# Kernel tuning notes

Hardware: AMD Instinct MI355X
Metric: run time of the kernel (lower is better)

## Reference

```python
import math
import jax
import jax.numpy as jnp
from jax import lax

D_MODEL = 2048
BATCH = 2
SEQ = 8192
DEPTH = 4

GRID_W = 64
CTX_LEN = 256
A_HEADS = 8
A_HEAD_DIM = 128
A_WIDTH = A_HEADS * A_HEAD_DIM
B_HEADS = 8
B_HEAD_DIM = 128
B_WIDTH = B_HEADS * B_HEAD_DIM
SHORT_CONV = 4
CHUNK = 64
RNN_WIDTH = D_MODEL
RNN_BLOCKS = 8
RNN_BLOCK = RNN_WIDTH // RNN_BLOCKS
RNN_CONV = 4
RG_C = 8.0
FFN_HIDDEN = ((8 * D_MODEL + 3 * 256 - 1) // (3 * 256)) * 256
N_EVEN = (DEPTH + 1) // 2
N_ODD = DEPTH // 2
DN_ALPHA = (2 * DEPTH) ** 0.25
DN_BETA = (8 * DEPTH) ** -0.25
EPS = 1e-6
EVEN_SPLIT_SIZES = (A_WIDTH, A_WIDTH, A_WIDTH, A_WIDTH, A_WIDTH, B_WIDTH, B_WIDTH, B_WIDTH, B_WIDTH, 2 * B_HEADS, 2 * B_HEADS)
EVEN_IN = 5 * A_WIDTH + 4 * B_WIDTH + 4 * B_HEADS


def _layer_norm(x, g, b):
    xf = x.astype(jnp.float32)
    mu = jnp.mean(xf, axis=-1, keepdims=True)
    var = jnp.mean(jnp.square(xf - mu), axis=-1, keepdims=True)
    return ((xf - mu) * lax.rsqrt(var + EPS) * g + b).astype(x.dtype)


def _rms_heads(o, w):
    of = o.astype(jnp.float32)
    of = of * lax.rsqrt(jnp.mean(jnp.square(of), axis=-1, keepdims=True) + EPS)
    return (of.reshape(o.shape[:2] + (-1,)) * w).astype(o.dtype)


def _l2norm(t):
    tf = t.astype(jnp.float32)
    return (tf * lax.rsqrt(jnp.sum(jnp.square(tf), axis=-1, keepdims=True) + EPS)).astype(t.dtype)


def _dwconv(x, w):
    k_w = w.shape[0]
    t_len = x.shape[1]
    left = k_w // 2
    xp = jnp.pad(x, ((0, 0), (left, k_w - 1 - left), (0, 0)))
    out = xp[:, 0:t_len] * w[0]
    for k in range(1, k_w):
        out = out + xp[:, k:k + t_len] * w[k]
    return out


def _split_cols(p, sizes):
    out, start = [], 0
    for s in sizes:
        out.append(p[..., start:start + s])
        start += s
    return out


def _to_chunks(t):
    bsz, t_len = t.shape[:2]
    t = t.reshape((bsz, t_len // CHUNK, CHUNK) + t.shape[2:])
    return jnp.swapaxes(jnp.moveaxis(t, 1, 0), 2, 3)


def _from_chunks(o):
    o = jnp.moveaxis(jnp.swapaxes(o, 2, 3), 0, 1)
    return o.reshape((o.shape[0], -1) + o.shape[3:])


def _hgrn2_scan(q, k, log_f, v, s0):
    dt = v.dtype
    q, k, log_f, v = (_to_chunks(t.astype(jnp.float32)) for t in (q, k, log_f, v))
    g_cum = jnp.cumsum(log_f, axis=-2)
    causal = jnp.tril(jnp.ones((CHUNK, CHUNK), dtype=bool))

    def step(s, inp):
        qc, kc, gc, vc = inp
        diff = gc[..., :, None, :] - gc[..., None, :, :]
        decay = jnp.exp(jnp.where(causal[:, :, None], diff, -jnp.inf))
        scores = jnp.einsum('bhtc,bhsc,bhtsc->bhts', qc, kc, decay)
        o = jnp.einsum('bhtc,bhcv->bhtv', qc * jnp.exp(gc), s) + jnp.einsum('bhts,bhsv->bhtv', scores, vc)
        g_last = gc[..., -1:, :]
        s = jnp.exp(g_last[..., 0, :])[..., None] * s + jnp.einsum('bhsc,bhsv->bhcv', kc * jnp.exp(g_last - gc), vc)
        return s, o

    s_final, o = lax.scan(step, s0, (q, k, g_cum, v))
    return _from_chunks(o).astype(dt), s_final


def _gdn_scan(q, k, v, g, beta, s0):
    dt = v.dtype
    dv = v.shape[-1]
    q, k, v, g, beta = (_to_chunks(t.astype(jnp.float32)) for t in (q, k, v, g, beta))
    g_cum = jnp.cumsum(g, axis=-1)
    causal = jnp.tril(jnp.ones((CHUNK, CHUNK), dtype=bool))
    strict = jnp.tril(jnp.ones((CHUNK, CHUNK), dtype=bool), -1)
    decay = jnp.exp(jnp.where(causal, g_cum[..., :, None] - g_cum[..., None, :], -jnp.inf))
    kb = k * beta[..., None]
    a_mat = jnp.where(strict, jnp.einsum('nbhtd,nbhsd->nbhts', kb, k) * decay, 0.0)
    rhs = jnp.concatenate([v * beta[..., None], kb * jnp.exp(g_cum)[..., None]], axis=-1)
    sol = lax.linalg.triangular_solve(jnp.eye(CHUNK, dtype=jnp.float32) + a_mat, rhs, left_side=True, lower=True)
    u, w = sol[..., :dv], sol[..., dv:]
    attn = jnp.einsum('nbhtd,nbhsd->nbhts', q, k) * decay

    def step(s, inp):
        qc, kc, gc, uc, wc, ac = inp
        v_new = uc - jnp.einsum('bhtc,bhcv->bhtv', wc, s)
        o = jnp.einsum('bhtc,bhcv->bhtv', qc * jnp.exp(gc)[..., None], s) + jnp.einsum('bhts,bhsv->bhtv', ac, v_new)
        g_last = gc[..., -1:]
        s = jnp.exp(g_last)[..., None] * s + jnp.einsum('bhsc,bhsv->bhcv', kc * jnp.exp(g_last - gc)[..., None], v_new)
        return s, o

    s_final, o = lax.scan(step, s0, (q, k, g_cum, u, w, attn))
    return _from_chunks(o).astype(dt), s_final


def _linear_scan(log_a, b, h0):
    dt = b.dtype
    a = jnp.exp(log_a.astype(jnp.float32))
    b = b.astype(jnp.float32)
    b = b.at[:, 0].add(a[:, 0] * h0)

    def combine(left, right):
        return left[0] * right[0], right[0] * left[1] + right[1]

    _, h = lax.associative_scan(combine, (a, b), axis=1)
    return h.astype(dt), h[:, -1]


def _bidir(scan_fn, ctx_fwd, ctx_bwd, lat_fwd, lat_bwd, s0):
    rev = lambda args: tuple(jnp.flip(t, axis=1) for t in args)
    oc_f, sc_f = scan_fn(*ctx_fwd, s0)
    ol_f, _ = scan_fn(*lat_fwd, sc_f)
    oc_b, sc_b = scan_fn(*rev(ctx_bwd), s0)
    ol_b, _ = scan_fn(*rev(lat_bwd), sc_b)
    return oc_f + jnp.flip(oc_b, axis=1), ol_f + jnp.flip(ol_b, axis=1)


def _even_prep(h, w_in, conv_w, a_log, dt_bias, lb):
    bsz, t_len = h.shape[:2]
    heads = lambda t, n: t.reshape(bsz, t_len, n, -1)
    aq, ai, af_fwd, af_bwd, ag, bq, bk, bv, bz, ba, bb = _split_cols(h @ w_in, EVEN_SPLIT_SIZES)
    a_q = heads(jax.nn.silu(aq), A_HEADS) * A_HEAD_DIM ** -0.5
    a_v = heads(ai, A_HEADS)
    hgrn = []
    for f_pre in (af_fwd, af_bwd):
        log_f = heads(jnp.log(lb + (1.0 - lb) * jax.nn.sigmoid(f_pre)), A_HEADS)
        hgrn.append((a_q, -jnp.expm1(log_f), log_f, a_v))
    qkv = jax.nn.silu(_dwconv(jnp.concatenate([bq, bk, bv], axis=-1), conv_w))
    bq, bk, bv = jnp.split(qkv, 3, axis=-1)
    b_q = _l2norm(heads(bq, B_HEADS)) * B_HEAD_DIM ** -0.5
    b_k = _l2norm(heads(bk, B_HEADS))
    b_v = heads(bv, B_HEADS)
    g = -jnp.exp(a_log) * jax.nn.softplus(ba.reshape(bsz, t_len, 2, B_HEADS) + dt_bias)
    beta = jax.nn.sigmoid(bb.reshape(bsz, t_len, 2, B_HEADS))
    gdn = [(b_q, b_k, b_v, g[:, :, d], beta[:, :, d]) for d in range(2)]
    return hgrn, gdn, ag, bz


def _even_mixer(hx, hc, w_in, conv_w, a_log, dt_bias, lb, norm_a, norm_b, w_out, need_ctx):
    bsz = hx.shape[0]
    hgrn_x, gdn_x, ag_x, bz_x = _even_prep(hx, w_in, conv_w, a_log, dt_bias, lb)
    hgrn_c, gdn_c, ag_c, bz_c = _even_prep(hc, w_in, conv_w, a_log, dt_bias, lb)
    s0_a = jnp.zeros((bsz, A_HEADS, A_HEAD_DIM, A_HEAD_DIM), jnp.float32)
    s0_b = jnp.zeros((bsz, B_HEADS, B_HEAD_DIM, B_HEAD_DIM), jnp.float32)
    oa_c, oa_x = _bidir(_hgrn2_scan, hgrn_c[0], hgrn_c[1], hgrn_x[0], hgrn_x[1], s0_a)
    ob_c, ob_x = _bidir(_gdn_scan, gdn_c[0], gdn_c[1], gdn_x[0], gdn_x[1], s0_b)

    def merge(oa, ob, ag, bz):
        ya = _rms_heads(oa, norm_a) * jax.nn.silu(ag)
        yb = _rms_heads(ob, norm_b) * jax.nn.silu(bz)
        return jnp.concatenate([ya, yb], axis=-1) @ w_out

    yx = merge(oa_x, ob_x, ag_x, bz_x)
    yc = merge(oa_c, ob_c, ag_c, bz_c) if need_ctx else None
    return yx, yc


def _odd_prep(h, w_in, conv_w, conv_b, gate_w, gate_b, lam):
    bsz, t_len = h.shape[:2]
    y_br, x_br = jnp.split(h @ w_in, 2, axis=-1)
    xc = _dwconv(x_br, conv_w) + conv_b
    gates = jnp.einsum('btnk,dgnkj->dgbtnj', xc.reshape(bsz, t_len, RNN_BLOCKS, RNN_BLOCK), gate_w)
    gates = gates.reshape(2, 2, bsz, t_len, RNN_WIDTH) + gate_b[:, :, None, None, :]
    r = jax.nn.sigmoid(gates[:, 0])
    i = jax.nn.sigmoid(gates[:, 1])
    log_a = -RG_C * r * jax.nn.softplus(-lam)[:, None, None, :]
    b = jnp.sqrt(-jnp.expm1(2.0 * log_a)) * (i * xc)
    return jax.nn.gelu(y_br), [(log_a[d], b[d]) for d in range(2)]


def _odd_mixer(hx, hc, w_in, conv_w, conv_b, gate_w, gate_b, lam, w_out, need_ctx):
    bsz, n_tok = hx.shape[:2]
    rows = n_tok // GRID_W
    hx_col = hx.reshape(bsz, rows, GRID_W, -1).transpose(0, 2, 1, 3).reshape(bsz, n_tok, -1)
    gx, dx = _odd_prep(hx_col, w_in, conv_w, conv_b, gate_w, gate_b, lam)
    gc, dc = _odd_prep(hc, w_in, conv_w, conv_b, gate_w, gate_b, lam)
    h0 = jnp.zeros((bsz, RNN_WIDTH), jnp.float32)
    rc, rx = _bidir(_linear_scan, dc[0], dc[1], dx[0], dx[1], h0)
    yx = ((gx * rx) @ w_out).reshape(bsz, GRID_W, rows, -1).transpose(0, 2, 1, 3).reshape(bsz, n_tok, -1)
    yc = (gc * rc) @ w_out if need_ctx else None
    return yx, yc


def _ffn(h, w_gu, w_down):
    gte, up = jnp.split(h @ w_gu, 2, axis=-1)
    return (jax.nn.silu(gte) * up) @ w_down


def _modulation(cond, w, b):
    return jnp.split(jax.nn.silu(cond) @ w + b, 6, axis=-1)


def setup_inputs(seed: int = 0) -> dict:
    key = jax.random.key(seed)
    ks = jax.random.split(key, 32)
    f32 = jnp.float32
    nrm = lambda i, shape, s: jax.random.normal(ks[i], shape, f32) * s
    a_log = jnp.log(jax.random.uniform(ks[20], (N_EVEN, 2, B_HEADS), f32, 1.0, 16.0))
    dt = jnp.exp(jax.random.uniform(ks[21], (N_EVEN, 2, B_HEADS), f32, math.log(1e-3), math.log(1e-1)))
    dt_bias = dt + jnp.log(-jnp.expm1(-dt))
    a_pow = jax.random.uniform(ks[22], (N_ODD, 2, RNN_WIDTH), f32, 0.9, 0.999) ** (1.0 / RG_C)
    lam = jnp.log(a_pow) - jnp.log1p(-a_pow)
# ... rest of the reference not shown
```

## Files before the change

kernel.hip:

```cpp
#include <hip/hip_runtime.h>
#include <cstdio>
#include <cstdint>
#ifndef MK_ONE_LAUNCH
#define MK_ONE_LAUNCH 1
#endif
namespace pg8 {
#define PG8_LAS __attribute__((address_space(3)))
typedef unsigned short bf16_t;
typedef short bf16x8 __attribute__((ext_vector_type(8)));
typedef float f32x4 __attribute__((ext_vector_type(4)));
typedef unsigned u32x4 __attribute__((ext_vector_type(4)));
typedef unsigned u32x2 __attribute__((ext_vector_type(2)));
constexpr int BM = 256, BK = 64, HALF = 128, HTB = HALF * BK * 2  , STAGE_BYTES = 8 * HTB, NXCD = 8, WGM = 8;
__host__ __device__ __forceinline__ int lds_byte(int r, int c) { const int st = (r >> 4) * 2 + (c >> 5), rr = r & 15, cc = c & 31, ob = rr * 64 + cc * 2; return st * 1024 + (ob ^ (((ob >> 9) & 1) << 5)); }
__host__ __device__ __forceinline__ void stage_rc(int b, int& R, int& C) { const int st = b / 1024, sb = b % 1024, swz = sb ^ (((sb >> 9) & 1) << 5); R = (st >> 1) * 16 + swz / 64; C = (st & 1) * 32 + (swz % 64) / 2; }
__host__ __device__ __forceinline__ int perm32(int rho) { const int n = rho >> 4, i = rho & 15; return 8 * (i >> 2) + 4 * n + (i & 3); }

struct Unit { int pm, pn, ka; };
struct Gemm { const bf16_t* A; const bf16_t* Bt; int M, N, K, lda, ldb; };

struct StaticOrder {
    int nM, nN, nwg, G, c;
    __host__ __device__ void init(int M, int N, int G_, int c_) { nM = M / BM; nN = N / BM; nwg = nM * nN; G = G_; c = c_; }
    __host__ __device__ bool next(int i, Unit& u) const {
        const long L = (long)i * G + c; if (L >= nwg) return false;
        int wgid = (int)L; { const int q = nwg / NXCD, r = nwg % NXCD, xcd = wgid % NXCD, off = wgid / NXCD; wgid = (xcd < r ? xcd * (q + 1) : r * (q + 1) + (xcd - r) * q) + off; }
        const int nig = WGM * nN, gid = wgid / nig, fm = gid * WGM, gsz = (nM - fm) < WGM ? (nM - fm) : WGM;
        u.pm = fm + ((wgid % nig) % gsz); u.pn = (wgid % nig) / gsz; u.ka = 0; return true;
    }
    __device__ __forceinline__ void a_ready(const Unit&) const {}
    __device__ __forceinline__ void done(const Unit&) const {}
};
struct GateOrder {
    int nM, nwg, G, c;
    __host__ __device__ void init(int M, int G_, int c_) { nM = M / BM; nwg = nM * 32; G = G_; c = c_; }
    __host__ __device__ bool next(int i, Unit& u) const {
        const long L = (long)i * G + c; if (L >= nwg) return false;
        const int l = (int)L, pn4 = l & 3, pm = (l >> 2) % nM, nb = (l >> 2) / nM;
        u.pm = pm; u.pn = nb * 4 + pn4; u.ka = nb * 256; return true;
    }
    __device__ __forceinline__ void a_ready(const Unit&) const {}
    __device__ __forceinline__ void done(const Unit&) const {}
};
typedef float f32x2c __attribute__((ext_vector_type(2))); typedef __bf16 bf16x2c __attribute__((ext_vector_type(2)));
__device__ __forceinline__ unsigned cvt_pk_bf16(float lo, float hi) { const f32x2c v = {lo, hi}; return __builtin_bit_cast(unsigned, __builtin_convertvector(v, bf16x2c)); }
template <class Epi, class Sched, bool ALIGN_EPI = false, bool SP2 = false>
__device__ __forceinline__ void gemm_phase(PG8_LAS unsigned char* lds, const Gemm g, const Sched& S, const Epi& E) {
    int tid = threadIdx.x; asm volatile("" : "+v"(tid)); const int wid = __builtin_amdgcn_readfirstlane(tid >> 6), lane = tid & 63, wr = wid >> 2, wc = wid & 3, fr = lane & 15, fq = lane >> 4;
    int nt = g.K / BK; asm volatile("" : "+s"(nt));
    unsigned voffA[2], voffB[2];
#pragma unroll
    for (int i = 0; i < 2; ++i) { int R, C; stage_rc(tid * 16 + i * 8192, R, C); const int Rb = Epi::PERM ? ((R & ~31) + perm32(R & 31)) : R;
        voffA[i] = (unsigned)(R * g.lda + C) * 2u; voffB[i] = (unsigned)(Rb * g.ldb + C) * 2u; }
    const size_t kstep = (size_t)(BK * 2);
    const size_t hstepA = (size_t)HALF * g.lda * 2, hstepB = (size_t)HALF * g.ldb * 2;
    const size_t tstepA = 2 * hstepA, tstepB = 2 * hstepB;
    const unsigned ldsw = (unsigned)wid * 1024u;
    const int aoff = lds_byte(wr * 64 + fr, fq * 8), boff = lds_byte(wc * 32 + fr, fq * 8);
#define PG8_SA(b, h) (((b) * 2 + (h)) * HTB)
#define PG8_SB(b, h) ((4 + (b) * 2 + (h)) * HTB)
#define PG8_STAGE(bufoff, gbase, voff) do { _Pragma("unroll") for (int _i = 0; _i < 2; ++_i) \
        __builtin_amdgcn_global_load_lds((const unsigned*)((const char*)(gbase) + (voff)[_i]), (PG8_LAS unsigned*)(lds + (bufoff) + ldsw + _i * 8192), 16, 0, 0); } while (0)
#define PG8_LDA(dst, b, h) do { _Pragma("unroll") for (int m = 0; m < 4; ++m) _Pragma("unroll") for (int k = 0; k < 2; ++k) dst[m][k] = *(const PG8_LAS bf16x8*)(lds + PG8_SA(b, h) + aoff + m * 2048 + k * 1024); } while (0)
#define PG8_LDB(dst, b, h) do { _Pragma("unroll") for (int n = 0; n < 2; ++n) _Pragma("unroll") for (int k = 0; k < 2; ++k) dst[n][k] = *(const PG8_LAS bf16x8*)(lds + PG8_SB(b, h) + boff + n * 2048 + k * 1024); } while (0)
#define PG8_MMA(ai, bj, At, Bt) do { __builtin_amdgcn_s_setprio(1); _Pragma("unroll") for (int m = 0; m < 4; ++m) _Pragma("unroll") for (int n = 0; n < 2; ++n) _Pragma("unroll") for (int k = 0; k < 2; ++k) \
        acc[ai][bj][m][n] = __builtin_amdgcn_mfma_f32_16x16x32_bf16(Bt[n][k], At[m][k], acc[ai][bj][m][n], 0, 0, 0); __builtin_amdgcn_s_setprio(0); } while (0)
#define PG8_WAIT_V(n) asm volatile("s_waitcnt vmcnt(" #n ")" ::: "memory")
#define PG8_WAIT_L(n) asm volatile("s_waitcnt lgkmcnt(" #n ")" ::: "memory")
#define PG8_BAR __builtin_amdgcn_s_barrier()
#define PG8_SCHED __builtin_amdgcn_sched_barrier(0)
    Unit cur, nxt; int ui = 0;
    if (!S.next(0, cur)) return;
    f32x4 acc[2][2][4][2];
#pragma unroll
    for (int a = 0; a < 2; ++a)
#pragma unroll
        for (int b = 0; b < 2; ++b)
#pragma unroll
            for (int m = 0; m < 4; ++m)
#pragma unroll
                for (int n = 0; n < 2; ++n) acc[a][b][m][n] = (f32x4){0.f, 0.f, 0.f, 0.f};
    bf16x8 At[4][2], B0[2][2], B1[2][2];
    const char* cA = (const char*)g.A + (size_t)cur.pm * tstepA + (size_t)cur.ka * 2; const char* cB = (const char*)g.Bt + (size_t)cur.pn * tstepB;
    S.a_ready(cur);
    if constexpr (SP2) {
        PG8_STAGE(PG8_SB(0, 0), cB, voffB); PG8_STAGE(PG8_SB(0, 1), cB + hstepB, voffB); PG8_STAGE(PG8_SA(0, 0), cA, voffA); PG8_STAGE(PG8_SA(0, 1), cA + hstepA, voffA);
        if (wr == 1) PG8_BAR;
        PG8_WAIT_V(2); PG8_BAR;
        PG8_STAGE(PG8_SB(1, 0), cB + kstep, voffB); PG8_STAGE(PG8_SA(1, 0), cA + kstep, voffA); PG8_STAGE(PG8_SB(1, 1), cB + hstepB + kstep, voffB);
        PG8_WAIT_V(6); PG8_BAR;
    } else {
        PG8_STAGE(PG8_SB(0, 0), cB, voffB); PG8_STAGE(PG8_SA(0, 0), cA, voffA); PG8_STAGE(PG8_SB(0, 1), cB + hstepB, voffB); PG8_STAGE(PG8_SA(0, 1), cA + hstepA, voffA);
        if (wr == 1) PG8_BAR;
        PG8_WAIT_V(4); PG8_BAR;
        PG8_STAGE(PG8_SB(1, 0), cB + kstep, voffB); PG8_STAGE(PG8_SA(1, 0), cA + kstep, voffA); PG8_STAGE(PG8_SB(1, 1), cB + hstepB + kstep, voffB);
        PG8_WAIT_V(6); PG8_BAR;
    }
    for (;;) {
        const bool has_next = S.next(ui + 1, nxt);
        const char* nA = has_next ? (const char*)g.A + (size_t)nxt.pm * tstepA + (size_t)nxt.ka * 2 : cA; const char* nB = has_next ? (const char*)g.Bt + (size_t)nxt.pn * tstepB : cB;
        for (int t = 0; t < nt; t += 2) {
            const bool last = (t == nt - 2);
            const char* a1 = cA + (size_t)(t + 1) * kstep;
            const char* a2 = last ? nA : cA + (size_t)(t + 2) * kstep; const char* b2 = last ? nB : cB + (size_t)(t + 2) * kstep;
            const char* a3 = a2 + kstep; const char* b3 = b2 + kstep;
            if (last && has_next) S.a_ready(nxt);
            if constexpr (SP2) {
            PG8_LDB(B0, 0, 0); PG8_LDB(B1, 0, 1); PG8_SCHED; PG8_LDA(At, 0, 0); PG8_STAGE(PG8_SA(1, 1), a1 + hstepA, voffA);
            PG8_WAIT_V(8); PG8_WAIT_L(0); PG8_BAR; PG8_MMA(0, 0, At, B0); PG8_MMA(0, 1, At, B1); PG8_BAR; PG8_SCHED;
            PG8_LDA(At, 0, 1); PG8_STAGE(PG8_SB(0, 0), b2, voffB); PG8_STAGE(PG8_SB(0, 1), b2 + hstepB, voffB); PG8_STAGE(PG8_SA(0, 0), a2, voffA);
            PG8_WAIT_V(8); PG8_WAIT_L(0); PG8_BAR; PG8_MMA(1, 0, At, B0); PG8_MMA(1, 1, At, B1); PG8_BAR; PG8_SCHED;
            PG8_LDB(B0, 1, 0); PG8_LDB(B1, 1, 1); PG8_SCHED; PG8_LDA(At, 1, 0); PG8_STAGE(PG8_SA(0, 1), a2 + hstepA, voffA);
            PG8_WAIT_V(8); PG8_WAIT_L(0); PG8_BAR; PG8_MMA(0, 0, At, B0); PG8_MMA(0, 1, At, B1); PG8_BAR; PG8_SCHED;
            PG8_LDA(At, 1, 1); PG8_STAGE(PG8_SB(1, 0), b3, voffB); PG8_STAGE(PG8_SB(1, 1), b3 + hstepB, voffB); PG8_STAGE(PG8_SA(1, 0), a3, voffA);
            PG8_WAIT_V(8); PG8_WAIT_L(0); PG8_BAR; PG8_MMA(1, 0, At, B0); PG8_MMA(1, 1, At, B1); PG8_BAR; PG8_SCHED;
            } else {
            PG8_LDB(B0, 0, 0); PG8_SCHED; PG8_LDA(At, 0, 0); PG8_STAGE(PG8_SA(1, 1), a1 + hstepA, voffA);
            PG8_WAIT_L(8); PG8_BAR; PG8_WAIT_L(0); PG8_MMA(0, 0, At, B0); PG8_BAR; PG8_SCHED;
            PG8_LDB(B1, 0, 1); PG8_STAGE(PG8_SB(0, 0), b2, voffB);
            PG8_BAR; PG8_WAIT_L(0); PG8_MMA(0, 1, At, B1); PG8_BAR;
            PG8_LDA(At, 0, 1); PG8_STAGE(PG8_SA(0, 0), a2, voffA);
            PG8_BAR; PG8_WAIT_L(0); PG8_MMA(1, 0, At, B0); PG8_BAR; PG8_SCHED;
            PG8_STAGE(PG8_SB(0, 1), b2 + hstepB, voffB);
            PG8_WAIT_V(6); PG8_BAR; PG8_MMA(1, 1, At, B1); PG8_BAR;
            PG8_LDB(B0, 1, 0); PG8_SCHED; PG8_LDA(At, 1, 0); PG8_STAGE(PG8_SA(0, 1), a2 + hstepA, voffA);
            PG8_WAIT_L(8); PG8_BAR; PG8_WAIT_L(0); PG8_MMA(0, 0, At, B0); PG8_BAR; PG8_SCHED;
            PG8_LDB(B1, 1, 1); PG8_STAGE(PG8_SB(1, 0), b3, voffB);
            PG8_BAR; PG8_WAIT_L(0); PG8_MMA(0, 1, At, B1); PG8_BAR;
            PG8_LDA(At, 1, 1); PG8_STAGE(PG8_SA(1, 0), a3, voffA);
            PG8_BAR; PG8_WAIT_L(0); PG8_MMA(1, 0, At, B0); PG8_BAR; PG8_SCHED;
            PG8_STAGE(PG8_SB(1, 1), b3 + hstepB, voffB);
            PG8_WAIT_V(6); PG8_BAR; PG8_MMA(1, 1, At, B1); PG8_BAR;
            }
// ... 55 lines not shown
constexpr size_t WS_WGU = WS_WOUTO + 2 * SZ_WSQ;
constexpr size_t WS_WDN = WS_WGU + 4 * SZ_WGU;
constexpr size_t WS_XA = al256(WS_WDN + 4 * SZ_WDN);
constexpr size_t SZ_F32ROW = (size_t)M * D * 4, SZ_BF16ROW = (size_t)M * D * 2, SZ_BF16HALF = (size_t)M * AW * 2;
constexpr size_t WS_Z = WS_XA + SZ_F32ROW;
constexpr size_t WS_HX = WS_Z + SZ_F32ROW;
constexpr size_t WS_MIX = WS_HX + SZ_BF16ROW;
constexpr size_t WS_MR = WS_MIX + SZ_BF16ROW;
constexpr size_t SZ_HRECS = (size_t)16896 * 9216, SZ_GRECS = (size_t)16896 * 17152;
constexpr size_t WS_HREC = WS_HX, WS_GREC = WS_HREC + SZ_HRECS;
constexpr size_t WS_QKVB = WS_MIX;
constexpr size_t WS_QA = al256(WS_GREC + SZ_GRECS), WS_VA = WS_QA + SZ_BF16HALF, WS_GA = WS_VA + SZ_BF16HALF, WS_ZB = WS_GA + SZ_BF16HALF;
constexpr size_t WS_LF = WS_ZB + SZ_BF16HALF;
constexpr size_t WS_GB = WS_LF + 2 * (size_t)M * AW * 4;
constexpr size_t WS_QB = WS_GB + (size_t)M * 32 * 4, WS_KB = WS_QB + SZ_BF16HALF, WS_VB = WS_KB + SZ_BF16HALF;
#ifdef EXP_B
constexpr size_t WS_OA = WS_HREC;
#else
constexpr size_t WS_OA = WS_LF;
#endif
constexpr size_t WS_OB = WS_OA + 2 * SZ_BF16HALF;
constexpr size_t WS_EVEN_END = WS_VB + SZ_BF16HALF;
#ifndef EXP_B
static_assert(WS_QKVB + (size_t)M * 3072 * 2 <= WS_QA && WS_OB + 2 * SZ_BF16HALF <= WS_GB, "even-layer overlays");
#endif
constexpr size_t WS_GY = WS_MR, WS_XBR = WS_GY + SZ_BF16ROW, WS_XC = WS_XBR + SZ_BF16ROW;
constexpr size_t WS_AB = WS_XC + SZ_BF16ROW;
constexpr size_t WS_R = WS_AB + 2 * (size_t)M * D * 4;
constexpr size_t WS_ODD_END = WS_R + 2 * SZ_BF16ROW;
constexpr size_t WS_ACT = WS_MR;
constexpr size_t WS_END = (WS_EVEN_END > WS_ODD_END ? WS_EVEN_END : WS_ODD_END);
static_assert(WS_ACT + (size_t)M * FF * 2 <= WS_END, "ACT fits the mixer region");
static_assert(WS_END <= (size_t)1536 * MiB, "workspace budget: d_ws is at least 4 x the largest input = 1536 MiB");
constexpr int CW_BAR = 4096;

constexpr int RING_OFF = 0, RING_BYTES = 131072;
constexpr int LDSCTL_OFF = RING_BYTES, MISC_OFF = LDSCTL_OFF + 320;
constexpr int LDS_BYTES = 147456;

#define GAS __attribute__((address_space(1)))
#define LAS __attribute__((address_space(3)))
typedef unsigned short bf16;
#define LDS_WAIT() asm volatile("s_waitcnt lgkmcnt(0)" ::: "memory")
#define VM_WAIT() asm volatile("s_waitcnt vmcnt(0)" ::: "memory")
__device__ __forceinline__ unsigned f2bf(float f) { unsigned u = __builtin_bit_cast(unsigned, f); return (u + 0x7fffu + ((u >> 16) & 1u)) >> 16; }
__device__ __forceinline__ unsigned pk2(float lo, float hi) { return f2bf(lo) | (f2bf(hi) << 16); }
__device__ __forceinline__ float bflo(unsigned u) { return __builtin_bit_cast(float, u << 16); }
__device__ __forceinline__ float bfhi(unsigned u) { return __builtin_bit_cast(float, u & 0xffff0000u); }
__device__ __forceinline__ float bf2f(bf16 h) { return __builtin_bit_cast(float, (unsigned)h << 16); }
__device__ __forceinline__ float sigm(float x) { return 1.f / (1.f + __expf(-x)); }
__device__ __forceinline__ float siluf(float x) { return x / (1.f + __expf(-x)); }
__device__ __forceinline__ float log1p_fast(float t) { const float p = t * (1.f + t * (-0.5f + t * (0.33333333f + t * (-0.25f + t * 0.2f)))); return t < 0.03f ? p : __logf(1.f + t); }
__device__ __forceinline__ float softplusf(float x) { return fmaxf(x, 0.f) + log1p_fast(__expf(-fabsf(x))); }
__device__ __forceinline__ float neg_expm1_fast(float x) { const float p = -x * (1.f + x * (0.5f + x * (0.16666667f + x * (0.041666668f + x * 0.0083333338f)))); return x > -0.25f ? p : 1.f - __expf(x); }
__device__ __forceinline__ float gelu_tanh(float x) { const float u = 0.7978845608028654f * (x + 0.044715f * x * x * x); return x / (1.f + __expf(-2.f * u)); }
__device__ __forceinline__ float wave_sum(float v) {
#pragma unroll
    for (int o = 1; o < 64; o <<= 1) v += __shfl_xor(v, o);
    return v;
}
__device__ __forceinline__ int mod_index(int row) { return row < SEQ ? 0 : (row < MX ? 1 : 2); }
__device__ __forceinline__ int perm_row(int r) { if (r >= MX) return r; const int b = r >> 13, t = r & 8191; return (b << 13) + ((t & 63) << 7) + (t >> 6); }
__device__ __forceinline__ int unperm_row(int r) { if (r >= MX) return r; const int b = r >> 13, i = r & 8191; return (b << 13) + ((i & 127) << 6) + (i >> 7); }
__device__ __forceinline__ int seq_row(int b, int dir, int s) {
    if (s < CTXL) { const int pos = dir ? (CTXL - 1 - s) : s; return MX + b * CTXL + pos; }
    const int p = s - CTXL, pos = dir ? (SEQ - 1 - p) : p; return b * SEQ + pos;
// ... 170 lines not shown
                for (int m = 0; m < 4; ++m) { const size_t ro = (size_t)(row0 + ai * 128 + m * 16) * D + ch;
                    const u32x2 xr = *(const u32x2*)(XC + ro); const float xc[4] = {bflo(xr.x), bfhi(xr.x), bflo(xr.y), bfhi(xr.y)};
                    u32x4 o;
#pragma unroll
                    for (int j = 0; j < 4; ++j) { const float r = sigm(acc[ai][0][m][n][j] + gr[j]), ig = sigm(acc[ai][1][m][n][j] + gi[j]);
                        const float la = r * sp[j], bb = __builtin_sqrtf(neg_expm1_fast(2.f * la)) * (ig * xc[j]); o[j] = pk2(la, bb); }
                    *(u32x4*)(ab + ro) = o; }
        }
    }
};
struct EpiResid {
    static constexpr bool PERM = false, AFTER_DRAIN = false;
    const float *r0, *r1; float* out; const float* gt; int permute;
    __device__ __forceinline__ void operator()(const f32x4 (&acc)[2][2][4][2], const Unit& u, int wr, int wc, int fr_, int fq_) const {
        int fr = fr_, fq = fq_; asm volatile("" : "+v"(fr), "+v"(fq));
        const int rowt = u.pm * 256, mi = mod_index(rowt), col0 = u.pn * 256 + wc * 32 + 4 * fq;
        f32x4 gv[2][2];
#pragma unroll
        for (int bj = 0; bj < 2; ++bj)
#pragma unroll
            for (int n = 0; n < 2; ++n) gv[bj][n] = *(const f32x4*)(gt + (size_t)mi * 12288 + col0 + bj * 128 + n * 16) + 1.0f;
#pragma unroll
        for (int ai = 0; ai < 2; ++ai)
#pragma unroll
            for (int m = 0; m < 4; ++m) { const int rr = rowt + ai * 128 + wr * 64 + m * 16 + fr, tok = permute ? unperm_row(rr) : rr;
                const float* rp = (tok < MX ? r0 + (size_t)tok * D : r1 + (size_t)(tok - MX) * D) + col0; float* op = out + (size_t)tok * D + col0;
#pragma unroll
                for (int bj = 0; bj < 2; ++bj)
#pragma unroll
                    for (int n = 0; n < 2; ++n) { const f32x4 rs = *(const f32x4*)(rp + bj * 128 + n * 16); *(f32x4*)(op + bj * 128 + n * 16) = rs * DN_ALPHA + gv[bj][n] * acc[ai][bj][m][n]; }
                asm volatile("" ::: "memory"); }
    }
};
struct EpiSwiGLU {
    static constexpr bool PERM = true, AFTER_DRAIN = false;
    bf16_t* ACT;
    __device__ __forceinline__ void operator()(const f32x4 (&acc)[2][2][4][2], const Unit& u, int wr, int wc, int fr_, int fq_) const {
        int fr = fr_, fq = fq_; asm volatile("" : "+v"(fr), "+v"(fq));
        const int row0 = u.pm * 256 + wr * 64 + fr, col0 = u.pn * 128 + wc * 32 + 8 * fq;
#pragma unroll
        for (int ai = 0; ai < 2; ++ai)
#pragma unroll
            for (int m = 0; m < 4; ++m) { f32x4 v0 = acc[ai][0][m][0], v1 = acc[ai][0][m][1]; const f32x4 u0 = acc[ai][1][m][0], u1 = acc[ai][1][m][1];
#pragma unroll
                for (int j = 0; j < 4; ++j) { v0[j] = siluf(v0[j]) * u0[j]; v1[j] = siluf(v1[j]) * u1[j]; }
                u32x4 w; w.x = cvt_pk_bf16(v0[0], v0[1]); w.y = cvt_pk_bf16(v0[2], v0[3]); w.z = cvt_pk_bf16(v1[0], v1[1]); w.w = cvt_pk_bf16(v1[2], v1[3]);
                *(u32x4*)(ACT + (size_t)(row0 + ai * 128 + m * 16) * FF + col0) = w; }
    }
};
struct Frame {
    LAS unsigned char* lds;
    int tid, lane, wave, G, gw, NGW;
};
struct Args { const float* in[25]; float* out; unsigned char* ws; int ph_lo, ph_hi; };

template <int MODE> __device__ __forceinline__ long src_off(int n, int nsrc) {
    if (MODE == 0) return n < nsrc ? (long)n : -1L;
    if (MODE == 1) { const int pn = n >> 8, bj = (n >> 7) & 1, jj = n & 127; return (long)bj * FF + pn * 128 + jj; }
    const int nb = n >> 10, c = n & 1023, pn4 = c >> 8, g = (c >> 7) & 1, jj = c & 127, d = pn4 >> 1, half = pn4 & 1;
    return (long)(((d * 2 + g) * 8 + nb) * 256) * 256 + half * 128 + jj;
}
template <int MODE> __device__ __forceinline__ void tr_item(const float* W, int ldin, int K, bf16* WT, int nout, int nsrc, LAS float* scr, int item, int lane) {
    const int nblk = nout / 32, kb = item / nblk, nb = item % nblk, k0 = 64 * kb, n0 = 32 * nb;
    const long off = src_off<MODE>(n0 + (lane & 31), nsrc);
#pragma unroll 8
    for (int i = 0; i < 32; ++i) { const int kk = 2 * i + (lane >> 5); scr[kk * 33 + (lane & 31)] = off >= 0 ? W[off + (size_t)(k0 + kk) * ldin] : 0.f; }
// ... 36 lines not shown
        if (done) continue;
#pragma unroll 1
        for (int l = 0; l < 4; ++l) {
            if (r < I_GU) { tr_item<1>(a.in[8] + (size_t)l * D * 2 * FF, 2 * FF, D, (bf16*)(ws + WS_WGU + l * SZ_WGU), 2 * FF, 2 * FF, scr, r, F.lane); break; } r -= I_GU;
            if (r < I_DN) { tr_item<0>(a.in[9] + (size_t)l * FF * D, D, FF, (bf16*)(ws + WS_WDN + l * SZ_WDN), D, D, scr, r, F.lane); break; } r -= I_DN;
        }
    }
}
__device__ __forceinline__ void ph_modreduce(Frame& F, const Args& a) {
    float* MOD = (float*)(a.ws + WS_MOD); const float* PART = (const float*)(a.ws + WS_PART); float* LB = (float*)(a.ws + WS_LB);
    const int gt = blockIdx.x * NTHREADS + F.tid, NT = F.G * NTHREADS;
    for (int i = gt; i < 4 * 3 * 12288; i += NT) { const int l = i / 36864, n = i % 12288; float s = a.in[5][l * 12288 + n];
#pragma unroll
        for (int kp = 0; kp < 8; ++kp) s += PART[(size_t)kp * 147456 + i];
        MOD[i] = s; }
    for (int i = gt; i < 2048; i += NT) { const int c = i & 1023; LB[i] = i < 1024 ? 0.f : sigm(a.in[14][1024 + c] - a.in[14][c]); }
}
__device__ __forceinline__ void store_hx(bf16* HX, int orow, const f32x4 (&v)[8], const float* sh, const float* sc, int lane) {
    unsigned long long* o8 = (unsigned long long*)(HX + (size_t)orow * D) + lane;
#pragma unroll
    for (int j = 0; j < 8; ++j) { const f32x4 s = *(const f32x4*)(sc + 4 * (lane + 64 * j)), h = *(const f32x4*)(sh + 4 * (lane + 64 * j)); const f32x4 y = v[j] * (s + 1.0f) + h;
        o8[64 * j] = (unsigned long long)pk2(y[0], y[1]) | ((unsigned long long)pk2(y[2], y[3]) << 32); }
}
__device__ __forceinline__ void ph_mod0(Frame& F, const Args& a) {
    const float* MOD = (const float*)(a.ws + WS_MOD); bf16* HX = (bf16*)(a.ws + WS_HX);
    for (int row = F.gw; row < M; row += F.NGW) {
        const float* p = row < MX ? a.in[0] + (size_t)row * D : a.in[2] + (size_t)(row - MX) * D; f32x4 v[8];
#pragma unroll
        for (int j = 0; j < 8; ++j) v[j] = *(const f32x4*)(p + 4 * (F.lane + 64 * j));
        const float* md = MOD + (size_t)mod_index(row) * 12288;
        store_hx(HX, row, v, md, md + D, F.lane);
    }
}
__device__ __forceinline__ void ph_ln(Frame& F, float* buf, int nrows, const float* g, const float* b, float* dout, bf16* HX, const float* modsh, const float* modsc, int permute) {
    for (int row0 = F.gw; row0 < nrows; row0 += 2 * F.NGW) {
        f32x4 v[2][8]; float s[2] = {0.f, 0.f}, q[2] = {0.f, 0.f};
#pragma unroll
        for (int u = 0; u < 2; ++u) { const int row = row0 + u * F.NGW; if (row < nrows) { const float* p = buf + (size_t)row * D;
#pragma unroll
            for (int jj = 0; jj < 8; ++jj) v[u][jj] = *(const f32x4*)(p + 4 * (F.lane + 64 * jj)); } else {
#pragma unroll
            for (int jj = 0; jj < 8; ++jj) v[u][jj] = (f32x4){0.f, 0.f, 0.f, 0.f}; } }
#pragma unroll
        for (int u = 0; u < 2; ++u)
#pragma unroll
            for (int jj = 0; jj < 8; ++jj) s[u] += (v[u][jj][0] + v[u][jj][1]) + (v[u][jj][2] + v[u][jj][3]);
#pragma unroll
        for (int u = 0; u < 2; ++u) { const float mean = wave_sum(s[u]) * (1.f / D);
#pragma unroll
            for (int jj = 0; jj < 8; ++jj) { v[u][jj] = v[u][jj] - mean; q[u] += (v[u][jj][0] * v[u][jj][0] + v[u][jj][1] * v[u][jj][1]) + (v[u][jj][2] * v[u][jj][2] + v[u][jj][3] * v[u][jj][3]); } }
#pragma unroll
        for (int u = 0; u < 2; ++u) { const int row = row0 + u * F.NGW; if (row >= nrows) continue;
            const float rstd = 1.f / sqrtf(wave_sum(q[u]) * (1.f / D) + LN_EPS);
            float* o = (dout ? dout : buf) + (size_t)row * D;
#pragma unroll
            for (int jj = 0; jj < 8; ++jj) { const f32x4 gg = *(const f32x4*)(g + 4 * (F.lane + 64 * jj)), bb = *(const f32x4*)(b + 4 * (F.lane + 64 * jj)); v[u][jj] = v[u][jj] * rstd * gg + bb; *(f32x4*)(o + 4 * (F.lane + 64 * jj)) = v[u][jj]; }
            if (HX) { const int mi = mod_index(row); store_hx(HX, permute ? perm_row(row) : row, v[u], modsh + (size_t)mi * 12288, modsc + (size_t)mi * 12288, F.lane); } }
    }
}
__device__ __forceinline__ void seg_bounds(int r, int& lo, int& hi) { if (r < MX) { lo = r & ~(SEQ - 1); hi = lo + SEQ; } else { lo = MX + ((r - MX) & ~(CTXL - 1)); hi = lo + CTXL; } }
__device__ __forceinline__ float row16_sum(float v) { v += __shfl_xor(v, 1); v += __shfl_xor(v, 2); v += __shfl_xor(v, 4); v += __shfl_xor(v, 8); return v; }
template <int MODE> __device__ __forceinline__ void ph_conv(Frame& F, const Args& a, int j) {
    constexpr int NG = MODE == 0 ? 6 : 4, LDI = MODE == 0 ? 3072 : D;
    const bf16* X = (const bf16*)(a.ws + (MODE == 0 ? WS_QKVB : WS_XBR));
    const float* cw = MODE == 0 ? a.in[11] + (size_t)j * 4 * 3072 : a.in[19] + (size_t)j * 4 * D;
    for (int it = F.gw; it < (M / 16) * NG; it += F.NGW) {
        const int si = it / NG, kg = it - si * NG, r0 = si * 16, ch = kg * 512 + 8 * F.lane;
        int lo, hi; seg_bounds(r0, lo, hi);
        float w[4][8];
#pragma unroll
        for (int k = 0; k < 4; ++k) { const f32x4 w0 = *(const f32x4*)(cw + k * LDI + ch), w1 = *(const f32x4*)(cw + k * LDI + ch + 4);
#pragma unroll
            for (int c = 0; c < 4; ++c) { w[k][c] = w0[c]; w[k][4 + c] = w1[c]; } }
// ... 445 lines not shown
    LAS unsigned char* ring = F.lds + RING_OFF;

    if (SITE(0) && IN(0)) { _Pragma("unroll 1") for (int rep_ = 0; rep_ < REPS(0); ++rep_) { LAUNDER(); ph_prologue(F, args); } SEAM(); }
    if (SITE(1) && IN(1)) { _Pragma("unroll 1") for (int rep_ = 0; rep_ < REPS(1); ++rep_) { LAUNDER(); ph_modreduce(F, args); } SEAM(); }
    if (SITE(2) && IN(2)) { _Pragma("unroll 1") for (int rep_ = 0; rep_ < REPS(2); ++rep_) { LAUNDER(); ph_mod0(F, args); } SEAM(); }
#pragma unroll 1
    for (int l = 0; l < DEPTH; ++l) {
        const int base = 3 + 10 * l, j = l >> 1; const bool last = (l == DEPTH - 1); const int Mo = last ? MX : M;
        const float* MODL = (const float*)(ws + WS_MOD) + (size_t)l * 3 * 12288;
        if ((l & 1) == 0) {
            if (SITE(3) && IN(base + 0)) { _Pragma("unroll 1") for (int rep_ = 0; rep_ < REPS(3); ++rep_) {
                pg8::Gemm g{HX, (const bf16*)(ws + WS_WINE + j * SZ_WINE), M, NE_INP, D, D, D}; pg8::StaticOrder S; S.init(M, NE_INP, F.G, (int)blockIdx.x);
                EpiEven1 E{(bf16*)(ws + WS_QA), (bf16*)(ws + WS_VA), (bf16*)(ws + WS_GA), (bf16*)(ws + WS_ZB), (bf16*)(ws + WS_QKVB), (float*)(ws + WS_LF), (float*)(ws + WS_GB),
                           (const float*)(ws + WS_LB) + j * AW, args.in[12] + j * 16, args.in[13] + j * 16};
                pg8::gemm_phase<EpiEven1, pg8::StaticOrder, true, true>(ring, g, S, E); } SEAM(); }
            if (SITE(4) && IN(base + 1)) { _Pragma("unroll 1") for (int rep_ = 0; rep_ < REPS(4); ++rep_) { LAUNDER(); ph_conv<0>(F, args, j); } SEAM(); }
            if (SITE(5) && IN(base + 2)) { _Pragma("unroll 1") for (int rep_ = 0; rep_ < REPS(5); ++rep_) { LAUNDER(); ph_even_s1(F, args); } SEAM(); }
            if (SITE(17) && IN(base + 3)) { _Pragma("unroll 1") for (int rep_ = 0; rep_ < REPS(17); ++rep_) { LAUNDER(); ph_even_s2(F, args, rep_); } SEAM(); }
            if (SITE(6) && IN(base + 4)) { _Pragma("unroll 1") for (int rep_ = 0; rep_ < REPS(6); ++rep_) { LAUNDER(); ph_merge(F, args, j); } SEAM(); }
        } else {
            if (SITE(7) && IN(base + 0)) { _Pragma("unroll 1") for (int rep_ = 0; rep_ < REPS(7); ++rep_) {
                pg8::Gemm g{HX, (const bf16*)(ws + WS_WINO + j * SZ_WINO), M, 2 * D, D, D, D}; pg8::StaticOrder S; S.init(M, 2 * D, F.G, (int)blockIdx.x);
                EpiOdd1 E{(bf16*)(ws + WS_GY), (bf16*)(ws + WS_XBR)};
                pg8::gemm_phase<EpiOdd1, pg8::StaticOrder, true, true>(ring, g, S, E); } SEAM(); }
            if (SITE(8) && IN(base + 1)) { _Pragma("unroll 1") for (int rep_ = 0; rep_ < REPS(8); ++rep_) { LAUNDER(); ph_conv<1>(F, args, j); } SEAM(); }
            if (SITE(9) && IN(base + 2)) { _Pragma("unroll 1") for (int rep_ = 0; rep_ < REPS(9); ++rep_) {
                pg8::Gemm g{(const bf16*)(ws + WS_XC), (const bf16*)(ws + WS_WGATE + j * SZ_WGATE), M, 8192, 256, D, 256}; pg8::GateOrder S; S.init(M, F.G, (int)blockIdx.x);
                EpiGates E{(const bf16*)(ws + WS_XC), (unsigned*)(ws + WS_AB), args.in[22] + (size_t)j * 4 * D, args.in[23] + (size_t)j * 2 * D};
                pg8::gemm_phase<EpiGates, pg8::GateOrder, true, true>(ring, g, S, E); } SEAM(); }
            if (SITE(10) && IN(base + 3)) { _Pragma("unroll 1") for (int rep_ = 0; rep_ < REPS(10); ++rep_) { LAUNDER(); ph_odd_l1(F, args); } SEAM(); }
            if (SITE(11) && IN(base + 4)) { _Pragma("unroll 1") for (int rep_ = 0; rep_ < REPS(11); ++rep_) { LAUNDER(); ph_odd_l3(F, args); } SEAM(); }
        }
        if (SITE(12) && IN(base + 5)) { _Pragma("unroll 1") for (int rep_ = 0; rep_ < REPS(12); ++rep_) {
            pg8::Gemm g{MIX, (const bf16*)((l & 1) ? ws + WS_WOUTO + j * SZ_WSQ : ws + WS_WOUTE + j * SZ_WSQ), Mo, D, D, D, D}; pg8::StaticOrder S; S.init(Mo, D, F.G, (int)blockIdx.x);
            EpiResid E{l == 0 ? args.in[0] : XA, l == 0 ? args.in[2] : XA + (size_t)MX * D, Z, MODL + 2 * D, l & 1};
            pg8::gemm_phase<EpiResid, pg8::StaticOrder, true, true>(ring, g, S, E); } SEAM(); }
        if (SITE(13) && IN(base + 6)) { _Pragma("unroll 1") for (int rep_ = 0; rep_ < REPS(13); ++rep_) { LAUNDER(); ph_ln(F, Z, Mo, args.in[6] + (size_t)(l * 2) * D, args.in[7] + (size_t)(l * 2) * D, nullptr, HX, MODL + 3 * D, MODL + 4 * D, 0); } SEAM(); }
        if (SITE(14) && IN(base + 7)) { _Pragma("unroll 1") for (int rep_ = 0; rep_ < REPS(14); ++rep_) {
            pg8::Gemm g{HX, (const bf16*)(ws + WS_WGU + l * SZ_WGU), Mo, 2 * FF, D, D, D}; pg8::StaticOrder S; S.init(Mo, 2 * FF, F.G, (int)blockIdx.x);
            EpiSwiGLU E{ACT};
            pg8::gemm_phase<EpiSwiGLU, pg8::StaticOrder, true, true>(ring, g, S, E); } SEAM(); }
        if (SITE(15) && IN(base + 8)) { _Pragma("unroll 1") for (int rep_ = 0; rep_ < REPS(15); ++rep_) {
            pg8::Gemm g{ACT, (const bf16*)(ws + WS_WDN + l * SZ_WDN), Mo, D, FF, FF, FF}; pg8::StaticOrder S; S.init(Mo, D, F.G, (int)blockIdx.x);
            EpiResid E{Z, Z + (size_t)MX * D, XA, MODL + 5 * D, 0};
            pg8::gemm_phase<EpiResid, pg8::StaticOrder, true, true>(ring, g, S, E); } SEAM(); }
        if (SITE(16) && IN(base + 9)) {
            const float* g1 = args.in[6] + (size_t)(l * 2 + 1) * D; const float* b1 = args.in[7] + (size_t)(l * 2 + 1) * D;
            LAUNDER(); if (last) ph_ln(F, XA, MX, g1, b1, args.out, nullptr, nullptr, nullptr, 0);
            else { LAUNDER(); ph_ln(F, XA, M, g1, b1, nullptr, HX, MODL + 3 * 12288, MODL + 3 * 12288 + D, (l + 1) & 1); SEAM(); } }
    }
#undef IN
#undef SEAM
}

extern "C" void kernel_launch(void* const* d_in, const int* in_sizes, int n_in, void* d_out, int out_size, void* d_ws, size_t ws_size, hipStream_t stream) {
    static int grid = 0;
    if (grid == 0) {
        if (n_in != 25 || in_sizes[0] != MX * D || out_size != MX * D || ws_size < WS_END) { fprintf(stderr, "kernel_launch: unexpected shapes (n_in %d, in0 %d, out %d, ws %zu < %zu); nothing launched\n", n_in, n_in > 0 ? in_sizes[0] : -1, out_size, ws_size, (size_t)WS_END); grid = -1; return; }
        int dev = 0, cus = 0, per_cu = 0;
        if (hipGetDevice(&dev) != hipSuccess || hipDeviceGetAttribute(&cus, hipDeviceAttributeMultiprocessorCount, dev) != hipSuccess) { grid = -1; return; }
        if (hipFuncSetAttribute((const void*)fwd, hipFuncAttributeMaxDynamicSharedMemorySize, LDS_BYTES) != hipSuccess) { fprintf(stderr, "kernel_launch: hipFuncSetAttribute failed\n"); grid = -1; return; }
        if (hipOccupancyMaxActiveBlocksPerMultiprocessor(&per_cu, (const void*)fwd, NTHREADS, LDS_BYTES) != hipSuccess || per_cu < 1) { fprintf(stderr, "kernel_launch: occupancy query says %d\n", per_cu); }
        (void)hipGetLastError();
        grid = cus;
    }
    if (grid < 0) return;
    if (hipMemsetAsync((char*)d_ws + WS_CTL, 0, CTL_ZERO_BYTES, stream) != hipSuccess) return;
    Args a{};
    for (int i = 0; i < 25; ++i) a.in[i] = (const float*)d_in[i];
    a.out = (float*)d_out; a.ws = (unsigned char*)d_ws;
#if MK_ONE_LAUNCH
    a.ph_lo = 0; a.ph_hi = N_PHASES;
    hipLaunchKernelGGL(fwd, dim3(grid), dim3(NTHREADS), LDS_BYTES, stream, a);
#else
    for (int ph = 0; ph < N_PHASES; ++ph) { if (!phase_used(ph)) continue; a.ph_lo = ph; a.ph_hi = ph + 1;
        hipLaunchKernelGGL(fwd, dim3(grid), dim3(NTHREADS), LDS_BYTES, stream, a); }
#endif
}
```

Before: 10.06 ms.

## Split-K the context-token tail of output and down-projection GEMMs into fp32 slabs

The context rows (512 rows, two 256-row M tiles) of the mixer output projection and the FFN down projection now run as a separate split-K GEMM. Sixteen output tiles are each split into 8 or 11 K slices, and every partial result is written to an fp32 workspace slab. The following LayerNorm phase sums the slices and applies the residual and gate for those rows. This spreads the small tail across many workgroups so it does not run as a long, poorly parallel final wave. In exchange it adds extra fp32 slab traffic and a reduction step inside the LayerNorm.

```diff
diff --git a/kernel.hip b/kernel.hip
--- a/kernel.hip
+++ b/kernel.hip
@@ -16,7 +16,7 @@
 __host__ __device__ __forceinline__ void stage_rc(int b, int& R, int& C) { const int st = b / 1024, sb = b % 1024, swz = sb ^ (((sb >> 9) & 1) << 5); R = (st >> 1) * 16 + swz / 64; C = (st & 1) * 32 + (swz % 64) / 2; }
 __host__ __device__ __forceinline__ int perm32(int rho) { const int n = rho >> 4, i = rho & 15; return 8 * (i >> 2) + 4 * n + (i & 3); }
 
-struct Unit { int pm, pn, ka; };
+struct Unit { int pm, pn, ka, kb; };
 struct Gemm { const bf16_t* A; const bf16_t* Bt; int M, N, K, lda, ldb; };
 
 struct StaticOrder {
@@ -26,7 +26,7 @@
         const long L = (long)i * G + c; if (L >= nwg) return false;
         int wgid = (int)L; { const int q = nwg / NXCD, r = nwg % NXCD, xcd = wgid % NXCD, off = wgid / NXCD; wgid = (xcd < r ? xcd * (q + 1) : r * (q + 1) + (xcd - r) * q) + off; }
         const int nig = WGM * nN, gid = wgid / nig, fm = gid * WGM, gsz = (nM - fm) < WGM ? (nM - fm) : WGM;
-        u.pm = fm + ((wgid % nig) % gsz); u.pn = (wgid % nig) / gsz; u.ka = 0; return true;
+        u.pm = fm + ((wgid % nig) % gsz); u.pn = (wgid % nig) / gsz; u.ka = 0; u.kb = 0; return true;
     }
     __device__ __forceinline__ void a_ready(const Unit&) const {}
     __device__ __forceinline__ void done(const Unit&) const {}
@@ -37,12 +37,21 @@
     __host__ __device__ bool next(int i, Unit& u) const {
         const long L = (long)i * G + c; if (L >= nwg) return false;
         const int l = (int)L, pn4 = l & 3, pm = (l >> 2) % nM, nb = (l >> 2) / nM;
-        u.pm = pm; u.pn = nb * 4 + pn4; u.ka = nb * 256; return true;
+        u.pm = pm; u.pn = nb * 4 + pn4; u.ka = nb * 256; u.kb = 0; return true;
     }
     __device__ __forceinline__ void a_ready(const Unit&) const {}
     __device__ __forceinline__ void done(const Unit&) const {}
 };
 typedef float f32x2c __attribute__((ext_vector_type(2))); typedef __bf16 bf16x2c __attribute__((ext_vector_type(2)));
+struct TailOrder {
+    int S, ks, c;
+    __host__ __device__ bool next(int i, Unit& u) const {
+        if (i != 0 || c >= 16 * S) return false;
+        const int un = c / S, sl = c - un * S; u.pm = 64 + (un >> 3); u.pn = un & 7; u.ka = sl * ks; u.kb = sl * ks; return true;
+    }
+    __device__ __forceinline__ void a_ready(const Unit&) const {}
+    __device__ __forceinline__ void done(const Unit&) const {}
+};
 __device__ __forceinline__ unsigned cvt_pk_bf16(float lo, float hi) { const f32x2c v = {lo, hi}; return __builtin_bit_cast(unsigned, __builtin_convertvector(v, bf16x2c)); }
 template <class Epi, class Sched, bool ALIGN_EPI = false, bool SP2 = false>
 __device__ __forceinline__ void gemm_phase(PG8_LAS unsigned char* lds, const Gemm g, const Sched& S, const Epi& E) {
@@ -81,7 +90,7 @@
 #pragma unroll
                 for (int n = 0; n < 2; ++n) acc[a][b][m][n] = (f32x4){0.f, 0.f, 0.f, 0.f};
     bf16x8 At[4][2], B0[2][2], B1[2][2];
-    const char* cA = (const char*)g.A + (size_t)cur.pm * tstepA + (size_t)cur.ka * 2; const char* cB = (const char*)g.Bt + (size_t)cur.pn * tstepB;
+    const char* cA = (const char*)g.A + (size_t)cur.pm * tstepA + (size_t)cur.ka * 2; const char* cB = (const char*)g.Bt + (size_t)cur.pn * tstepB + (size_t)cur.kb * 2;
     S.a_ready(cur);
     if constexpr (SP2) {
         PG8_STAGE(PG8_SB(0, 0), cB, voffB); PG8_STAGE(PG8_SB(0, 1), cB + hstepB, voffB); PG8_STAGE(PG8_SA(0, 0), cA, voffA); PG8_STAGE(PG8_SA(0, 1), cA + hstepA, voffA);
@@ -98,7 +107,7 @@
     }
     for (;;) {
         const bool has_next = S.next(ui + 1, nxt);
-        const char* nA = has_next ? (const char*)g.A + (size_t)nxt.pm * tstepA + (size_t)nxt.ka * 2 : cA; const char* nB = has_next ? (const char*)g.Bt + (size_t)nxt.pn * tstepB : cB;
+        const char* nA = has_next ? (const char*)g.A + (size_t)nxt.pm * tstepA + (size_t)nxt.ka * 2 : cA; const char* nB = has_next ? (const char*)g.Bt + (size_t)nxt.pn * tstepB + (size_t)nxt.kb * 2 : cB;
         for (int t = 0; t < nt; t += 2) {
             const bool last = (t == nt - 2);
             const char* a1 = cA + (size_t)(t + 1) * kstep;
@@ -220,6 +229,8 @@
 constexpr size_t WS_END = (WS_EVEN_END > WS_ODD_END ? WS_EVEN_END : WS_ODD_END);
 static_assert(WS_ACT + (size_t)M * FF * 2 <= WS_END, "ACT fits the mixer region");
 static_assert(WS_END <= (size_t)1536 * MiB, "workspace budget: d_ws is at least 4 x the largest input = 1536 MiB");
+constexpr size_t WS_SLAB = WS_END;
+static_assert(WS_SLAB + (size_t)176 * 65536 * 4 <= (size_t)1536 * MiB, "slab fits");
 constexpr int CW_BAR = 4096;
 
 constexpr int RING_OFF = 0, RING_BYTES = 131072;
@@ -456,6 +467,22 @@
                 asm volatile("" ::: "memory"); }
     }
 };
+struct EpiSlab {
+    static constexpr bool PERM = false, AFTER_DRAIN = false;
+    float* slab; int S, ks;
+    __device__ __forceinline__ void operator()(const f32x4 (&acc)[2][2][4][2], const Unit& u, int wr, int wc, int fr_, int fq_) const {
+        int fr = fr_, fq = fq_; asm volatile("" : "+v"(fr), "+v"(fq));
+        float* base = slab + (size_t)((((u.pm - 64) * 8 + u.pn) * S) + u.ka / ks) * 65536 + (wr * 64 + fr) * 256 + wc * 32 + 4 * fq;
+#pragma unroll
+        for (int ai = 0; ai < 2; ++ai)
+#pragma unroll
+            for (int m = 0; m < 4; ++m)
+#pragma unroll
+                for (int bj = 0; bj < 2; ++bj)
+#pragma unroll
+                    for (int n = 0; n < 2; ++n) *(f32x4*)(base + (ai * 128 + m * 16) * 256 + bj * 128 + n * 16) = acc[ai][bj][m][n];
+    }
+};
 struct EpiSwiGLU {
     static constexpr bool PERM = true, AFTER_DRAIN = false;
     bf16_t* ACT;
@@ -558,13 +585,21 @@
         store_hx(HX, row, v, md, md + D, F.lane);
     }
 }
-__device__ __forceinline__ void ph_ln(Frame& F, float* buf, int nrows, const float* g, const float* b, float* dout, bf16* HX, const float* modsh, const float* modsc, int permute) {
+struct TailSrc { const float* slab; int S; const float* resid; const float* gt; };
+__device__ __forceinline__ void ph_ln(Frame& F, float* buf, int nrows, const float* g, const float* b, float* dout, bf16* HX, const float* modsh, const float* modsc, int permute, const TailSrc ts) {
     for (int row0 = F.gw; row0 < nrows; row0 += 2 * F.NGW) {
         f32x4 v[2][8]; float s[2] = {0.f, 0.f}, q[2] = {0.f, 0.f};
 #pragma unroll
         for (int u = 0; u < 2; ++u) { const int row = row0 + u * F.NGW; if (row < nrows) { const float* p = buf + (size_t)row * D;
-#pragma unroll
-            for (int jj = 0; jj < 8; ++jj) v[u][jj] = *(const f32x4*)(p + 4 * (F.lane + 64 * jj)); } else {
+            if (ts.slab && row >= MX) { const int rc = row - MX, pmc = rc >> 8, rr = rc & 255;
+#pragma unroll
+                for (int jj = 0; jj < 8; ++jj) { const int col = 4 * (F.lane + 64 * jj); f32x4 acc = {0.f, 0.f, 0.f, 0.f};
+                    const float* sp = ts.slab + (size_t)((pmc * 8 + jj) * ts.S) * 65536 + rr * 256 + 4 * F.lane;
+                    for (int s2 = 0; s2 < ts.S; ++s2) acc += *(const f32x4*)(sp + (size_t)s2 * 65536);
+                    v[u][jj] = *(const f32x4*)(ts.resid + (size_t)rc * D + col) * DN_ALPHA + (*(const f32x4*)(ts.gt + col) + 1.0f) * acc; }
+            } else {
+#pragma unroll
+            for (int jj = 0; jj < 8; ++jj) v[u][jj] = *(const f32x4*)(p + 4 * (F.lane + 64 * jj)); } } else {
 #pragma unroll
             for (int jj = 0; jj < 8; ++jj) v[u][jj] = (f32x4){0.f, 0.f, 0.f, 0.f}; } }
 #pragma unroll
@@ -1076,22 +1111,30 @@
             if (SITE(11) && IN(base + 4)) { _Pragma("unroll 1") for (int rep_ = 0; rep_ < REPS(11); ++rep_) { LAUNDER(); ph_odd_l3(F, args); } SEAM(); }
         }
         if (SITE(12) && IN(base + 5)) { _Pragma("unroll 1") for (int rep_ = 0; rep_ < REPS(12); ++rep_) {
-            pg8::Gemm g{MIX, (const bf16*)((l & 1) ? ws + WS_WOUTO + j * SZ_WSQ : ws + WS_WOUTE + j * SZ_WSQ), Mo, D, D, D, D}; pg8::StaticOrder S; S.init(Mo, D, F.G, (int)blockIdx.x);
-            EpiResid E{l == 0 ? args.in[0] : XA, l == 0 ? args.in[2] : XA + (size_t)MX * D, Z, MODL + 2 * D, l & 1};
-            pg8::gemm_phase<EpiResid, pg8::StaticOrder, true, true>(ring, g, S, E); } SEAM(); }
-        if (SITE(13) && IN(base + 6)) { _Pragma("unroll 1") for (int rep_ = 0; rep_ < REPS(13); ++rep_) { LAUNDER(); ph_ln(F, Z, Mo, args.in[6] + (size_t)(l * 2) * D, args.in[7] + (size_t)(l * 2) * D, nullptr, HX, MODL + 3 * D, MODL + 4 * D, 0); } SEAM(); }
+            const bf16* Wt = (const bf16*)((l & 1) ? ws + WS_WOUTO + j * SZ_WSQ : ws + WS_WOUTE + j * SZ_WSQ);
+            { pg8::Gemm g{MIX, Wt, MX, D, D, D, D}; pg8::StaticOrder S; S.init(MX, D, F.G, (int)blockIdx.x);
+              EpiResid E{l == 0 ? args.in[0] : XA, l == 0 ? args.in[2] : XA + (size_t)MX * D, Z, MODL + 2 * D, l & 1};
+              pg8::gemm_phase<EpiResid, pg8::StaticOrder, true, true>(ring, g, S, E); }
+            if (!last) { pg8::Gemm g{MIX, Wt, M, D, 256, D, D}; pg8::TailOrder S{8, 256, (int)blockIdx.x};
+              EpiSlab E{(float*)(ws + WS_SLAB), 8, 256};
+              pg8::gemm_phase<EpiSlab, pg8::TailOrder, true, true>(ring, g, S, E); } } SEAM(); }
+        if (SITE(13) && IN(base + 6)) { _Pragma("unroll 1") for (int rep_ = 0; rep_ < REPS(13); ++rep_) { LAUNDER(); ph_ln(F, Z, Mo, args.in[6] + (size_t)(l * 2) * D, args.in[7] + (size_t)(l * 2) * D, nullptr, HX, MODL + 3 * D, MODL + 4 * D, 0, TailSrc{last ? nullptr : (const float*)(ws + WS_SLAB), 8, l == 0 ? args.in[2] : XA + (size_t)MX * D, MODL + 2 * 12288 + 2 * D}); } SEAM(); }
         if (SITE(14) && IN(base + 7)) { _Pragma("unroll 1") for (int rep_ = 0; rep_ < REPS(14); ++rep_) {
             pg8::Gemm g{HX, (const bf16*)(ws + WS_WGU + l * SZ_WGU), Mo, 2 * FF, D, D, D}; pg8::StaticOrder S; S.init(Mo, 2 * FF, F.G, (int)blockIdx.x);
             EpiSwiGLU E{ACT};
             pg8::gemm_phase<EpiSwiGLU, pg8::StaticOrder, true, true>(ring, g, S, E); } SEAM(); }
         if (SITE(15) && IN(base + 8)) { _Pragma("unroll 1") for (int rep_ = 0; rep_ < REPS(15); ++rep_) {
-            pg8::Gemm g{ACT, (const bf16*)(ws + WS_WDN + l * SZ_WDN), Mo, D, FF, FF, FF}; pg8::StaticOrder S; S.init(Mo, D, F.G, (int)blockIdx.x);
-            EpiResid E{Z, Z + (size_t)MX * D, XA, MODL + 5 * D, 0};
-            pg8::gemm_phase<EpiResid, pg8::StaticOrder, true, true>(ring, g, S, E); } SEAM(); }
+            const bf16* Wt = (const bf16*)(ws + WS_WDN + l * SZ_WDN);
+            { pg8::Gemm g{ACT, Wt, MX, D, FF, FF, FF}; pg8::StaticOrder S; S.init(MX, D, F.G, (int)blockIdx.x);
+              EpiResid E{Z, Z + (size_t)MX * D, XA, MODL + 5 * D, 0};
+              pg8::gemm_phase<EpiResid, pg8::StaticOrder, true, true>(ring, g, S, E); }
+            if (!last) { pg8::Gemm g{ACT, Wt, M, D, 512, FF, FF}; pg8::TailOrder S{11, 512, (int)blockIdx.x};
+              EpiSlab E{(float*)(ws + WS_SLAB), 11, 512};
+              pg8::gemm_phase<EpiSlab, pg8::TailOrder, true, true>(ring, g, S, E); } } SEAM(); }
         if (SITE(16) && IN(base + 9)) {
             const float* g1 = args.in[6] + (size_t)(l * 2 + 1) * D; const float* b1 = args.in[7] + (size_t)(l * 2 + 1) * D;
-            LAUNDER(); if (last) ph_ln(F, XA, MX, g1, b1, args.out, nullptr, nullptr, nullptr, 0);
-            else { LAUNDER(); ph_ln(F, XA, M, g1, b1, nullptr, HX, MODL + 3 * 12288, MODL + 3 * 12288 + D, (l + 1) & 1); SEAM(); } }
+            LAUNDER(); if (last) ph_ln(F, XA, MX, g1, b1, args.out, nullptr, nullptr, nullptr, 0, TailSrc{nullptr, 0, nullptr, nullptr});
+            else { LAUNDER(); ph_ln(F, XA, M, g1, b1, nullptr, HX, MODL + 3 * 12288, MODL + 3 * 12288 + D, (l + 1) & 1, TailSrc{(const float*)(ws + WS_SLAB), 11, Z + (size_t)MX * D, MODL + 2 * 12288 + 5 * D}); SEAM(); } }
     }
 #undef IN
 #undef SEAM
```

After: 9.977 ms. No clear change (-0.8%).
